# Performance work log

Measured on AMD Instinct MI355X. Metric: run time of the kernel, lower is better.

The kernel has to match this reference:

```python
"""Two layers of a bidirectional hybrid encoder trunk with parallel head groups.

Each layer: RMSNorm -> one combined input projection whose columns are split
among three token-mixer head groups that all read the same normalised input:
  A) bidirectional gated linear attention (GLA, chunked, low-rank per-key decay)
  B) bidirectional HGRN2 gated linear recurrence with state expansion and a
     learned per-layer forget-gate lower bound that grows with depth
  C) multi-head latent attention (low-rank q / kv latents, decoupled rotary key)
The three group outputs are concatenated over head groups and mapped by one
output projection, then a residual add; then RMSNorm -> SwiGLU FFN -> residual.
A final RMSNorm closes the trunk.

Inputs:  x (BATCH, SEQ, D_MODEL) float32, positions (BATCH, SEQ) int32, weights.
Output:  (BATCH, SEQ, D_MODEL).
"""
import jax, jax.numpy as jnp
from jax import lax
import numpy as np

D_MODEL = 2048
BATCH = 2
SEQ = 16384
DEPTH = 2

GLA_HEADS = 4
GLA_DK = 64
GLA_DV = 128
GLA_GATE_RANK = 16
GLA_GATE_TEMP = 16.0
HGRN_HEADS = 4
HGRN_DK = 128
HGRN_DV = 128
MLA_HEADS = 8
MLA_Q_RANK = 512
MLA_KV_RANK = 512
MLA_NOPE = 128
MLA_ROPE = 64
MLA_DV = 128
ROPE_THETA = 10000.0
GLA_WIDTH = GLA_HEADS * GLA_DV
HGRN_WIDTH = HGRN_HEADS * HGRN_DV
MLA_WIDTH = MLA_HEADS * MLA_DV
MIX_WIDTH = GLA_WIDTH + HGRN_WIDTH + MLA_WIDTH
IN_SPLITS = (
    GLA_HEADS * GLA_DK,
    GLA_HEADS * GLA_DK,
    GLA_WIDTH,
    GLA_GATE_RANK,
    GLA_GATE_RANK,
    GLA_WIDTH,
    HGRN_HEADS * HGRN_DK,
    HGRN_HEADS * HGRN_DK,
    HGRN_HEADS * HGRN_DK,
    HGRN_WIDTH,
    HGRN_WIDTH,
    MLA_Q_RANK,
    MLA_KV_RANK,
    MLA_ROPE,
)
D_IN = sum(IN_SPLITS)
D_FF = ((8 * D_MODEL // 3 + 255) // 256) * 256
CHUNK = 64
Q_BLOCK = 128
EPS = 1e-6


def rmsnorm(x, g):
    xf = x.astype(jnp.float32)
    y = xf * lax.rsqrt(jnp.mean(xf * xf, axis=-1, keepdims=True) + EPS) * g.astype(jnp.float32)
    return y.astype(x.dtype)


def to_heads(a, n_heads):
    b, t, _ = a.shape
    return a.reshape(b, t, n_heads, -1).transpose(0, 2, 1, 3).astype(jnp.float32)


def chunk_gated_scan(q, k, v, log_g):
    """S_t = diag(exp(log_g_t)) S_{t-1} + k_t^T v_t ; o_t = q_t S_t, chunkwise.
    q, k, log_g: (B, H, T, dk); v: (B, H, T, dv); float32."""
    b, h, t, dk = q.shape
    dv = v.shape[-1]
    n = t // CHUNK

    def to_chunks(a):
        return a.reshape(b, h, n, CHUNK, a.shape[-1]).transpose(2, 0, 1, 3, 4)

    qc, kc, vc = to_chunks(q), to_chunks(k), to_chunks(v)
    gc = jnp.cumsum(to_chunks(log_g), axis=3)
    mask = jnp.tril(jnp.ones((CHUNK, CHUNK), dtype=bool))

    def step(state, inp):
        q_, k_, v_, g_ = inp
        diff = g_[:, :, :, None, :] - g_[:, :, None, :, :]
        decay = jnp.exp(jnp.where(mask[:, :, None], diff, -jnp.inf))
        att = jnp.einsum('bhid,bhjd,bhijd->bhij', q_, k_, decay)
        o = (jnp.einsum('bhij,bhjv->bhiv', att, v_)
             + jnp.einsum('bhid,bhdv->bhiv', q_ * jnp.exp(g_), state))
        g_last = g_[:, :, -1:, :]
        k_dec = k_ * jnp.exp(g_last - g_)
        state = (state * jnp.exp(g_last[:, :, 0, :])[..., None]
                 + jnp.einsum('bhjd,bhjv->bhdv', k_dec, v_))
        return state, o

    s0 = jnp.zeros((b, h, dk, dv), jnp.float32)
    _, o = lax.scan(step, s0, (qc, kc, vc, gc))
    return o.transpose(1, 2, 0, 3, 4).reshape(b, h, t, dv)


def bidir_gated(q, k_f, k_b, v, lg_f, lg_b):
    def flip(a):
        return jnp.flip(a, axis=2)
    o_f = chunk_gated_scan(q, k_f, v, lg_f)
    o_b = flip(chunk_gated_scan(flip(q), flip(k_b), flip(v), flip(lg_b)))
    return o_f + o_b


def gated_out_norm(o, u_g, gain, n_heads):
    b, h, t, dv = o.shape
    o = o.transpose(0, 2, 1, 3)
    g = u_g.astype(jnp.float32).reshape(b, t, h, dv)
    return (rmsnorm(o, gain) * jax.nn.silu(g)).reshape(b, t, h * dv)


def gla_mixer(u_q, u_k, u_v, u_af, u_ab, u_g, gate_up, gate_bias, out_norm):
    q = to_heads(u_q, GLA_HEADS) * (GLA_DK ** -0.5)
    k = to_heads(u_k, GLA_HEADS)
    v = to_heads(u_v, GLA_HEADS)

    def log_decay(u_a, d):
        z = u_a.astype(jnp.float32) @ gate_up[d].astype(jnp.float32) + gate_bias[d].astype(jnp.float32)
        return to_heads(jax.nn.log_sigmoid(z) / GLA_GATE_TEMP, GLA_HEADS)

    o = bidir_gated(q, k, k, v, log_decay(u_af, 0), log_decay(u_ab, 1))
    return gated_out_norm(o, u_g, out_norm, GLA_HEADS).astype(u_q.dtype)


def hgrn2_mixer(u_q, u_ff, u_fb, u_i, u_g, lower_bound, out_norm):
    q = to_heads(jax.nn.silu(u_q.astype(jnp.float32)), HGRN_HEADS)
    v = to_heads(u_i, HGRN_HEADS)

    def gates(u_f, lb):
        z = to_heads(u_f, HGRN_HEADS)
        lb = lb.reshape(1, HGRN_HEADS, 1, HGRN_DK)
        key = (1.0 - lb) * jax.nn.sigmoid(-z)
        log_f = jnp.logaddexp(jnp.log(lb), jnp.log1p(-lb) + jax.nn.log_sigmoid(z))
        return key, log_f

    k_f, lf_f = gates(u_ff, lower_bound[0])
    k_b, lf_b = gates(u_fb, lower_bound[1])
    o = bidir_gated(q, k_f, k_b, v, lf_f, lf_b)
    return gated_out_norm(o, u_g, out_norm, HGRN_HEADS).astype(u_q.dtype)


def rope(x, cos, sin):
    x1, x2 = jnp.split(x, 2, axis=-1)
    return jnp.concatenate([x1 * cos - x2 * sin, x2 * cos + x1 * sin], axis=-1)


def mla_mixer(u_cq, u_ckv, u_kr, cos, sin, qa_norm, w_qb, kva_norm, w_kvb):
    b, t, _ = u_cq.shape
    dqk = MLA_NOPE + MLA_ROPE
    q = (rmsnorm(u_cq, qa_norm) @ w_qb).reshape(b, t, MLA_HEADS, dqk)
    q_rope = rope(q[..., MLA_NOPE:], cos[:, :, None, :], sin[:, :, None, :])
    q = jnp.concatenate([q[..., :MLA_NOPE], q_rope], axis=-1)
    kv = (rmsnorm(u_ckv, kva_norm) @ w_kvb).reshape(b, t, MLA_HEADS, MLA_NOPE + MLA_DV)
    k_rope = rope(u_kr, cos, sin)
    k = jnp.concatenate(
        [kv[..., :MLA_NOPE], jnp.broadcast_to(k_rope[:, :, None, :], (b, t, MLA_HEADS, MLA_ROPE))], axis=-1)
    kh = k.transpose(0, 2, 1, 3)
    vh = kv[..., MLA_NOPE:].transpose(0, 2, 1, 3)
    scale = dqk ** -0.5
    nb = t // Q_BLOCK
    qb = q.reshape(b, nb, Q_BLOCK, MLA_HEADS, dqk).transpose(1, 0, 3, 2, 4)

    def attend(qi):
        s = jnp.einsum('bhqd,bhkd->bhqk', qi, kh).astype(jnp.float32) * scale
        p = jax.nn.softmax(s, axis=-1).astype(vh.dtype)
        return jnp.einsum('bhqk,bhkd->bhqd', p, vh)

    o = lax.map(attend, qb)
    return o.transpose(1, 0, 3, 2, 4).reshape(b, t, MLA_WIDTH)


def swiglu(h, w1, w3, w2):
    return (jax.nn.silu(h @ w1) * (h @ w3)) @ w2


def setup_inputs(seed: int = 0) -> dict:
    key = jax.random.key(seed)
    ks = jax.random.split(key, 20)
    f32 = jnp.float32

    def nrm(k, shape, fan_in):
        return jax.random.normal(k, shape, f32) * (fan_in ** -0.5)

    def gain(k, shape):
        return 1.0 + 0.02 * jax.random.normal(k, shape, f32)

    x = jax.random.normal(ks[0], (BATCH, SEQ, D_MODEL), f32)
    offsets = jax.random.randint(ks[1], (BATCH, 1), 0, 4096)
    positions = (jnp.arange(SEQ, dtype=jnp.int32)[None, :] + offsets).astype(jnp.int32)
    return {
        "x": x,
        "positions": positions,
        "w_in": nrm(ks[2], (DEPTH, D_MODEL, D_IN), D_MODEL),
        "gla_gate_up": nrm(ks[3], (DEPTH, 2, GLA_GATE_RANK, GLA_HEADS * GLA_DK), GLA_GATE_RANK),
        "gla_gate_bias": 0.1 * jax.random.normal(ks[4], (DEPTH, 2, GLA_HEADS * GLA_DK), f32),
        "gla_out_norm": gain(ks[5], (DEPTH, GLA_DV)),
        "hgrn_lb_logits": 0.5 * jax.random.normal(ks[6], (2, DEPTH, HGRN_HEADS * HGRN_DK), f32),
        "hgrn_out_norm": gain(ks[7], (DEPTH, HGRN_DV)),
        "mla_qa_norm": gain(ks[8], (DEPTH, MLA_Q_RANK)),
        "mla_w_qb": nrm(ks[9], (DEPTH, MLA_Q_RANK, MLA_HEADS * (MLA_NOPE + MLA_ROPE)), MLA_Q_RANK),
        "mla_kva_norm": gain(ks[10], (DEPTH, MLA_KV_RANK)),
        "mla_w_kvb": nrm(ks[11], (DEPTH, MLA_KV_RANK, MLA_HEADS * (MLA_NOPE + MLA_DV)), MLA_KV_RANK),
        "w_out": nrm(ks[12], (DEPTH, MIX_WIDTH, D_MODEL), MIX_WIDTH),
        "norm_mix": gain(ks[13], (DEPTH, D_MODEL)),
        "norm_ffn": gain(ks[14], (DEPTH, D_MODEL)),
        "ffn_w1": nrm(ks[15], (DEPTH, D_MODEL, D_FF), D_MODEL),
        "ffn_w3": nrm(ks[16], (DEPTH, D_MODEL, D_FF), D_MODEL),
        "ffn_w2": nrm(ks[17], (DEPTH, D_FF, D_MODEL), D_FF),
        "norm_final": gain(ks[18], (D_MODEL,)),
    }


def reference(x, positions, w_in, gla_gate_up, gla_gate_bias, gla_out_norm, hgrn_lb_logits,
              hgrn_out_norm, mla_qa_norm, mla_w_qb, mla_kva_norm, mla_w_kvb, w_out,
              norm_mix, norm_ffn, ffn_w1, ffn_w3, ffn_w2, norm_final):
    inv_freq = 1.0 / (ROPE_THETA ** (jnp.arange(0, MLA_ROPE, 2, dtype=jnp.float32) / MLA_ROPE))
    ang = positions.astype(jnp.float32)[..., None] * inv_freq
    cos = jnp.cos(ang).astype(x.dtype)
    sin = jnp.sin(ang).astype(x.dtype)
    lb_cum = jnp.cumsum(jax.nn.softmax(hgrn_lb_logits.astype(jnp.float32), axis=1), axis=1)
    lower_bounds = lb_cum - lb_cum[:, :1]
    split_idx = np.cumsum(IN_SPLITS)[:-1].tolist()

    h = x
    for l in range(DEPTH):
        u = rmsnorm(h, norm_mix[l]) @ w_in[l]
        (gq, gk, gv, gaf, gab, gg, hq, hff, hfb, hi, hg, cq, ckv, kr) = jnp.split(u, split_idx, axis=-1)
        y_gla = gla_mixer(gq, gk, gv, gaf, gab, gg, gla_gate_up[l], gla_gate_bias[l], gla_out_norm[l])
        y_hgrn = hgrn2_mixer(hq, hff, hfb, hi, hg, lower_bounds[:, l], hgrn_out_norm[l])
        y_mla = mla_mixer(cq, ckv, kr, cos, sin, mla_qa_norm[l], mla_w_qb[l], mla_kva_norm[l], mla_w_kvb[l])
        mixed = jnp.concatenate([y_gla, y_hgrn, y_mla.astype(h.dtype)], axis=-1)
        h = h + mixed @ w_out[l]
        h = h + swiglu(rmsnorm(h, norm_ffn[l]), ffn_w1[l], ffn_w3[l], ffn_w2[l])
    return rmsnorm(h, norm_final)
```

## Files before the change

### kernel.hip

```cpp
#include <hip/hip_runtime.h>
#include <hip/hip_cooperative_groups.h>
#include <cstdint>
#include <cstdio>
namespace cg = cooperative_groups;
#ifndef PROBE_GEMM_REP
#define PROBE_GEMM_REP 1
#endif
#ifndef PROBE_SCAN_REP
#define PROBE_SCAN_REP 1
#endif
#ifndef PROBE_CVT_REP
#define PROBE_CVT_REP 1
#endif
#ifndef PROBE_ATT_REP
#define PROBE_ATT_REP 1
#endif
#ifndef PH_ATT
#define PH_ATT 1
#endif
#ifndef PH_S1
#define PH_S1 1
#endif
#ifndef PH_S2
#define PH_S2 1
#endif
#ifndef PH_S3
#define PH_S3 1
#endif
#ifndef PH_GEMM
#define PH_GEMM 63
#endif
#ifndef PH_MISC
#define PH_MISC 1
#endif

#define LAS __attribute__((address_space(3)))
typedef unsigned short bf16_t;
typedef short bf16x8 __attribute__((ext_vector_type(8)));
typedef short s16x4 __attribute__((ext_vector_type(4)));
typedef float f32x2 __attribute__((ext_vector_type(2)));
typedef float f32x4 __attribute__((ext_vector_type(4)));
typedef float f32x16 __attribute__((ext_vector_type(16)));
typedef unsigned u32x2 __attribute__((ext_vector_type(2)));
typedef unsigned u32x4 __attribute__((ext_vector_type(4)));

constexpr int NB = 2, T = 16384, M = NB * T, DM = 2048, DIN = 5216, DINP = 5376, DFF = 5632, DEPTH = 2;
constexpr int C_GQ = 0, C_GK = 256, C_GV = 512, C_GAF = 1024, C_GAB = 1040, C_GG = 1056, C_HQ = 1568, C_HFF = 2080, C_HFB = 2592, C_HI = 3104, C_HG = 3616,
              C_CQ = 4128, C_CKV = 4640, C_KR = 5152;
constexpr float EPS = 1e-6f;
constexpr int NCH = T / 64;
constexpr size_t MiB = 1048576;
constexpr size_t WS_WIN = 0, WS_WQB = 21 * MiB, WS_WKVB = WS_WQB + 3 * MiB / 2, WS_WOUT = WS_WKVB + 2 * MiB, WS_W13 = WS_WOUT + 8 * MiB, WS_W2 = WS_W13 + 44 * MiB;
constexpr size_t WS_XN = 99 * MiB, WS_U = 227 * MiB, WS_Q = 563 * MiB, WS_KN = 659 * MiB, WS_V = 723 * MiB, WS_KR = 787 * MiB, WS_SG = 791 * MiB, WS_SH = 855 * MiB,
                 WS_DG = 983 * MiB, WS_DH = 984 * MiB, WS_COS = 986 * MiB, WS_SIN = 990 * MiB, WS_LB = 994 * MiB, WS_BAR = 995 * MiB, WS_RSQ = WS_BAR + 4096, WS_END = 996 * MiB, WS_HB = WS_U, WS_HID = WS_U + 128 * MiB;
static_assert(WS_W2 + 22 * MiB <= WS_XN, "weights");
constexpr int LDS_BYTES = 131072;

struct KArgs { const void* in[19]; float* out; unsigned char* ws; };

__device__ __forceinline__ float bf2f(unsigned v) { return __uint_as_float(v << 16); }
__device__ __forceinline__ unsigned f2bf(float f) { unsigned u = __float_as_uint(f); return (u + 0x7fffu + ((u >> 16) & 1u)) >> 16; }
__device__ __forceinline__ unsigned pk2(float lo, float hi) { return f2bf(lo) | (f2bf(hi) << 16); }
typedef __bf16 bf16x2_t __attribute__((ext_vector_type(2)));
__device__ __forceinline__ unsigned cvt_pk_bf16(float lo, float hi) { f32x2 v = {lo, hi}; bf16x2_t b = __builtin_convertvector(v, bf16x2_t); return __builtin_bit_cast(unsigned, b); }
__device__ __forceinline__ float wave_sum(float v) {
#pragma unroll
    for (int o = 1; o < 64; o <<= 1) v += __shfl_xor(v, o);
    return v;
}
__device__ __forceinline__ unsigned char* opq(unsigned char* q) { asm volatile("" : "+s"(q)); return q; }
__device__ __forceinline__ int opaque_tid() { int t = threadIdx.x; asm volatile("" : "+v"(t)); return t; }
#define DBGF(ws_, cond_, bit_) do { if (cond_) atomicOr((unsigned*)((ws_) + WS_BAR) + 32, (unsigned)(bit_)); } while (0)
__device__ __forceinline__ bool badf(float v) { return !(fabsf(v) < 1e30f); }
__device__ __forceinline__ float sigmoid_(float z) { return 1.f / (1.f + __expf(-z)); }
__device__ __forceinline__ float silu_(float z) { return z * sigmoid_(z); }
__device__ __forceinline__ float logsigmoid_(float z) { return fminf(z, 0.f) - log1pf(__expf(-fabsf(z))); }
__device__ __forceinline__ void unpack8(bf16x8 v, float* f) {
#pragma unroll
    for (int e = 0; e < 8; ++e) f[e] = bf2f((unsigned)(unsigned short)v[e]);
}
__device__ __forceinline__ bf16x8 pack8(const float* f) {
    u32x4 w = {cvt_pk_bf16(f[0], f[1]), cvt_pk_bf16(f[2], f[3]), cvt_pk_bf16(f[4], f[5]), cvt_pk_bf16(f[6], f[7])};
    return __builtin_bit_cast(bf16x8, w);
}

namespace pg8 {
#define PG8_LAS __attribute__((address_space(3)))
constexpr int BM = 256, BK = 64, HALF = 128, HTB = HALF * BK * 2, STAGE_BYTES = 8 * HTB, NXCD = 8, WGM = 8;
__host__ __device__ __forceinline__ int lds_byte(int r, int c) { const int st = (r >> 4) * 2 + (c >> 5), rr = r & 15, cc = c & 31, ob = rr * 64 + cc * 2; return st * 1024 + (ob ^ (((ob >> 9) & 1) << 5)); }
__host__ __device__ __forceinline__ void stage_rc(int b, int& R, int& C) { const int st = b / 1024, sb = b % 1024, swz = sb ^ (((sb >> 9) & 1) << 5); R = (st >> 1) * 16 + swz / 64; C = (st & 1) * 32 + (swz % 64) / 2; }
__host__ __device__ __forceinline__ int perm32(int rho) { const int n = rho >> 4, i = rho & 15; return 8 * (i >> 2) + 4 * n + (i & 3); }
struct Unit { int pm, pn; };
struct Gemm { const bf16_t* A; const bf16_t* Bt; int M, N, K, lda, ldb; };
struct StaticOrder {
    int nM, nN, nwg, G, c;
    __host__ __device__ void init(int M_, int N_, int G_, int c_) { nM = M_ / BM; nN = N_ / BM; nwg = nM * nN; G = G_; c = c_; }
    __host__ __device__ bool next(int i, Unit& u) const {
        const long L = (long)i * G + c; if (L >= nwg) return false;
        int wgid = (int)L; { const int q = nwg / NXCD, r = nwg % NXCD, xcd = wgid % NXCD, off = wgid / NXCD; wgid = (xcd < r ? xcd * (q + 1) : r * (q + 1) + (xcd - r) * q) + off; }
        const int nig = WGM * nN, gid = wgid / nig, fm = gid * WGM, gsz = (nM - fm) < WGM ? (nM - fm) : WGM;
        u.pm = fm + ((wgid % nig) % gsz); u.pn = (wgid % nig) / gsz; return true;
    }
    __device__ __forceinline__ void a_ready(const Unit&) const {}
    __device__ __forceinline__ void done(const Unit&) const {}
};
template <class Epi, class Sched, bool ALIGN_EPI = false, bool SP2 = false>
__device__ __forceinline__ void gemm_phase(PG8_LAS unsigned char* lds, const Gemm g, const Sched& S, const Epi& E) {
    const int tid = opaque_tid(), wid = __builtin_amdgcn_readfirstlane(tid >> 6), lane = tid & 63, wr = wid >> 2, wc = wid & 3, fr = lane & 15, fq = lane >> 4;
    const int K = g.K, nt = K / BK;
    unsigned voffA[2], voffB[2];
#pragma unroll
    for (int i = 0; i < 2; ++i) { int R, C; stage_rc(tid * 16 + i * 8192, R, C); const int Rb = Epi::PERM ? ((R & ~31) + perm32(R & 31)) : R;
        voffA[i] = (unsigned)(R * g.lda + C) * 2u; voffB[i] = (unsigned)(Rb * g.ldb + C) * 2u; }
    const size_t kstep = (size_t)(BK * 2);
    const size_t hstepA = (size_t)HALF * g.lda * 2, hstepB = (size_t)HALF * g.ldb * 2;
    const size_t tstepA = 2 * hstepA, tstepB = 2 * hstepB;
    const unsigned ldsw = (unsigned)wid * 1024u;
    const int aoff = lds_byte(wr * 64 + fr, fq * 8), boff = lds_byte(wc * 32 + fr, fq * 8);
#define PG8_SA(b, h) (((b) * 2 + (h)) * HTB)
#define PG8_SB(b, h) ((4 + (b) * 2 + (h)) * HTB)
#define PG8_STAGE(bufoff, gbase, voff) do { _Pragma("unroll") for (int _i = 0; _i < 2; ++_i) \
        __builtin_amdgcn_global_load_lds((const unsigned*)((const char*)(gbase) + (voff)[_i]), (PG8_LAS unsigned*)(lds + (bufoff) + ldsw + _i * 8192), 16, 0, 0); } while (0)
#define PG8_LDA(dst, b, h) do { _Pragma("unroll") for (int m = 0; m < 4; ++m) _Pragma("unroll") for (int k = 0; k < 2; ++k) dst[m][k] = *(const PG8_LAS bf16x8*)(lds + PG8_SA(b, h) + aoff + m * 2048 + k * 1024); } while (0)
#define PG8_LDB(dst, b, h) do { _Pragma("unroll") for (int n = 0; n < 2; ++n) _Pragma("unroll") for (int k = 0; k < 2; ++k) dst[n][k] = *(const PG8_LAS bf16x8*)(lds + PG8_SB(b, h) + boff + n * 2048 + k * 1024); } while (0)
#define PG8_MMA(ai, bj, At, Bt) do { __builtin_amdgcn_s_setprio(1); _Pragma("unroll") for (int m = 0; m < 4; ++m) _Pragma("unroll") for (int n = 0; n < 2; ++n) _Pragma("unroll") for (int k = 0; k < 2; ++k) \
        acc[ai][bj][m][n] = __builtin_amdgcn_mfma_f32_16x16x32_bf16(Bt[n][k], At[m][k], acc[ai][bj][m][n], 0, 0, 0); __builtin_amdgcn_s_setprio(0); } while (0)
#define PG8_WAIT_V(n) asm volatile("s_waitcnt vmcnt(" #n ")" ::: "memory")
#define PG8_WAIT_L(n) asm volatile("s_waitcnt lgkmcnt(" #n ")" ::: "memory")
#define PG8_BAR __builtin_amdgcn_s_barrier()
// ... 287 lines not shown
#define SWAIT() do { if constexpr (SDEPTH == 2) asm volatile("s_waitcnt vmcnt(5)" ::: "memory"); else asm volatile("s_waitcnt vmcnt(0)" ::: "memory"); } while (0)
#define RESC(a) do { if (__any((a) < 1.f)) { if (hi == 0) al_l[r32] = (a); asm volatile("s_waitcnt lgkmcnt(0)" ::: "memory"); \
    _Pragma("unroll") for (int d = 0; d < 4; ++d) _Pragma("unroll") for (int r = 0; r < 16; ++r) o[d][r] *= al_l[crow(r, hi)]; } } while (0)
  f32x16 pA0, pA1, pB0, pB1; float mnA, mnB, alA, alB; bf16x8 pa0, pa1, pa2, pa3; const int NT = T / KVBLK;
  constexpr int SE = 0, SO = SDEPTH - 1;
  SLOAD(SE, 0); asm volatile("s_waitcnt vmcnt(0)" ::: "memory"); SWRITE(0, SE); __syncthreads();
  qkt(pA0, pA1, K_lds, qr, qL, r32, hi); partialSM(pA0, pA1, m_reg, mnA, alA);
  SLOAD(SO, KVBLK); if constexpr (SDEPTH == 2) { if (2 < NT) SLOAD(SE, 2 * KVBLK); }
  SWAIT(); SWRITE(1, SO); __syncthreads();
  for (int j = 1; j + 1 < NT; j += 2) {
    SBAR(); qkt(pB0, pB1, K_lds + SHM_K, qr, qL, r32, hi);
    finishSM(pA0, pA1, alA, l_reg, pa0, pa1, pa2, pa3); SBAR();
    SLOAD(SO, (j + SDEPTH) * KVBLK); SBAR();
    pv_d0(o, vb0, pa0, pa1, pa2, pa3); partialSM(pB0, pB1, m_reg, mnB, alB);
    __syncthreads(); SWAIT(); SWRITE(0, SE);
    RESC(alB); __syncthreads();
    SBAR(); qkt(pA0, pA1, K_lds, qr, qL, r32, hi);
    finishSM(pB0, pB1, alB, l_reg, pa0, pa1, pa2, pa3); SBAR();
    if (SDEPTH == 1 || j + 3 < NT) SLOAD(SE, (j + 1 + SDEPTH) * KVBLK); SBAR();
    pv_d0(o, vb0 + (int)SHM_V, pa0, pa1, pa2, pa3); partialSM(pA0, pA1, m_reg, mnA, alA);
    __syncthreads(); SWAIT(); SWRITE(1, SO);
    RESC(alA); __syncthreads();
  }
  SBAR(); qkt(pB0, pB1, K_lds + SHM_K, qr, qL, r32, hi);
  finishSM(pA0, pA1, alA, l_reg, pa0, pa1, pa2, pa3); SBAR();
  pv_d0(o, vb0, pa0, pa1, pa2, pa3); partialSM(pB0, pB1, m_reg, mnB, alB);
  __syncthreads(); RESC(alB);
  finishSM(pB0, pB1, alB, l_reg, pa0, pa1, pa2, pa3); SBAR();
  pv_d0(o, vb0 + (int)SHM_V, pa0, pa1, pa2, pa3);
  if (hi == 0) li_l[r32] = l_reg; asm volatile("s_waitcnt lgkmcnt(0)" ::: "memory");
  float rli[16];
#pragma unroll
  for (int r = 0; r < 16; ++r) rli[r] = __builtin_amdgcn_rcpf(li_l[crow(r, hi)]);
  bf16_t* Ow = Ob + (long)(wid * 32) * DM;
#pragma unroll
  for (int r = 0; r < 16; ++r) { int orow = crow(r, hi);
#pragma unroll
    for (int d0 = 0; d0 < 4; ++d0) Ow[(long)orow * DM + d0 * 32 + r32] = (bf16_t)f2bf(o[d0][r] * rli[r]); }
#undef SLOAD
#undef SWRITE
#undef SWAIT
#undef RESC
  __syncthreads();
}
}
namespace scan {
constexpr int LDT = 72;
constexpr int SC_G = 0, SC_K = 33792, SC_QT = SC_K + 17408, SC_QG = SC_QT + 17408, SC_VT = SC_QG + 17408, SC_P = SC_VT + 18432, SC_SEG = SC_P + 9216, SC_RSQ = SC_SEG + 4096,
              SC_END = SC_RSQ + 2048, SC_KDT = SC_QT;
static_assert(SC_END <= LDS_BYTES, "scan LDS");

template <int TYPE> struct Cfg { static constexpr int DK = TYPE ? 128 : 64, LDG = DK + 4, LDK_ = DK + 8, ND8 = DK / 8; };

template <int TYPE>
__device__ __forceinline__ void load_lg_k(const KArgs& a, int l, int h, int dir, size_t tok0, LAS unsigned char* lds, int tid) {
    unsigned char* const wsb = opq(a.ws);
    using C = Cfg<TYPE>;
    const bf16_t* u = (const bf16_t*)(wsb + WS_U);
    LAS float* G = (LAS float*)(lds + SC_G); LAS bf16_t* Kb = (LAS bf16_t*)(lds + SC_K);
    if constexpr (TYPE == 1) {
        const float* lbp = (const float*)(wsb + WS_LB) + (dir * DEPTH + l) * 512 + h * 128;
#pragma unroll
        for (int e2 = 0; e2 < 2; ++e2) { const int task = tid + 512 * e2, i = task >> 4, d8 = task & 15;
            const bf16x8 z8 = *(const bf16x8*)(u + (tok0 + i) * DINP + (dir ? C_HFB : C_HFF) + h * 128 + d8 * 8);
            float z[8], lg[8], kk[8]; unpack8(z8, z);
            const f32x4 lb0 = *(const f32x4*)(lbp + d8 * 8), lb1 = *(const f32x4*)(lbp + d8 * 8 + 4);
            const float lb[8] = {lb0[0], lb0[1], lb0[2], lb0[3], lb1[0], lb1[1], lb1[2], lb1[3]};
#pragma unroll
            for (int e = 0; e < 8; ++e) { const float sg = sigmoid_(fmaxf(z[e], -80.f)); lg[e] = __logf(lb[e] + (1.f - lb[e]) * sg); kk[e] = (1.f - lb[e]) * (1.f - sg); }
            *(LAS f32x4*)(G + i * C::LDG + d8 * 8) = (f32x4){lg[0], lg[1], lg[2], lg[3]}; *(LAS f32x4*)(G + i * C::LDG + d8 * 8 + 4) = (f32x4){lg[4], lg[5], lg[6], lg[7]};
            *(LAS bf16x8*)(Kb + i * C::LDK_ + d8 * 8) = pack8(kk); }
    } else {
        const int i = tid >> 3, d8 = tid & 7;
        const bf16_t* ur = u + (tok0 + i) * DINP;
        float ua[16]; unpack8(*(const bf16x8*)(ur + (dir ? C_GAB : C_GAF)), ua); unpack8(*(const bf16x8*)(ur + (dir ? C_GAB : C_GAF) + 8), ua + 8);
        const float* up = (const float*)a.in[3] + (size_t)((l * 2 + dir) * 16) * 256 + h * 64 + d8 * 8;
        const float* bs = (const float*)a.in[4] + (l * 2 + dir) * 256 + h * 64 + d8 * 8;
        f32x4 z0 = *(const f32x4*)bs, z1 = *(const f32x4*)(bs + 4);
#pragma unroll
        for (int r = 0; r < 16; ++r) { z0 += ua[r] * *(const f32x4*)(up + r * 256); z1 += ua[r] * *(const f32x4*)(up + r * 256 + 4); }
        f32x4 g0, g1;
#pragma unroll
        for (int e = 0; e < 4; ++e) { g0[e] = logsigmoid_(z0[e]) * (1.f / 16.f); g1[e] = logsigmoid_(z1[e]) * (1.f / 16.f); }
        *(LAS f32x4*)(G + i * C::LDG + d8 * 8) = g0; *(LAS f32x4*)(G + i * C::LDG + d8 * 8 + 4) = g1;
        *(LAS bf16x8*)(Kb + i * C::LDK_ + d8 * 8) = *(const bf16x8*)(ur + C_GK + h * 64 + d8 * 8);
    }
}
template <int TYPE>
__device__ __forceinline__ void cumsum_g(int dir, LAS unsigned char* lds, int tid) {
    using C = Cfg<TYPE>; constexpr int NSEG = 512 / C::DK, SEGL = 64 / NSEG;
    LAS float* G = (LAS float*)(lds + SC_G); LAS float* SG = (LAS float*)(lds + SC_SEG);
    const int d = tid % C::DK, seg = tid / C::DK;
    __syncthreads();
    float run = 0.f;
#pragma unroll
    for (int ii = 0; ii < SEGL; ++ii) { const int i = seg * SEGL + (dir ? SEGL - 1 - ii : ii); run += G[i * C::LDG + d]; G[i * C::LDG + d] = run; }
    SG[seg * 128 + d] = run;
    __syncthreads();
    float off = 0.f;
#pragma unroll
    for (int s = 0; s < NSEG; ++s) { const bool before = dir ? (s > seg) : (s < seg); if (before) off += SG[s * 128 + d]; }
#pragma unroll
    for (int ii = 0; ii < SEGL; ++ii) { const int i = seg * SEGL + ii; G[i * C::LDG + d] += off; }
    __syncthreads();
}
__device__ __forceinline__ void load_vT(const bf16_t* vsrc, LAS unsigned char* lds, int tid, unsigned char* wsd) {
    LAS bf16_t* VT = (LAS bf16_t*)(lds + SC_VT);
#pragma unroll
    for (int e2 = 0; e2 < 2; ++e2) { const int task = tid + 512 * e2, i = task & 63, v8 = task >> 6;
        const bf16x8 x = *(const bf16x8*)(vsrc + (size_t)i * DINP + v8 * 8);
#pragma unroll
        for (int e = 0; e < 8; ++e) { VT[(v8 * 8 + e) * LDT + i] = (bf16_t)x[e]; } }
}

template <int TYPE>
__device__ __forceinline__ void pass1_item(const KArgs& a, int l, int item, LAS unsigned char* lds) {
    unsigned char* const wsb = opq(a.ws);
    const int tid = opaque_tid();
    using C = Cfg<TYPE>; constexpr int DK = C::DK;
    const int c = item & (NCH - 1), dir = (item >> 8) & 1, h = (item >> 9) & 3, b = item >> 11;
    const size_t tok0 = (size_t)b * T + (size_t)c * 64;
    const bf16_t* u = (const bf16_t*)(wsb + WS_U);
    const int wid = tid >> 6, lane = tid & 63, fr = lane & 15, fq = lane >> 4;
    __syncthreads();
    load_lg_k<TYPE>(a, l, h, dir, tok0, lds, tid);
    load_vT(u + tok0 * DINP + (TYPE ? C_HI : C_GV) + h * 128, lds, tid, wsb);
    cumsum_g<TYPE>(dir, lds, tid);
    LAS float* G = (LAS float*)(lds + SC_G); LAS bf16_t* Kb = (LAS bf16_t*)(lds + SC_K); LAS bf16_t* KDT = (LAS bf16_t*)(lds + SC_KDT); LAS bf16_t* VT = (LAS bf16_t*)(lds + SC_VT);
    const int last = dir ? 0 : 63;
    float* Dout = (float*)(wsb + (TYPE ? WS_DH : WS_DG)) + (size_t)item * DK;
#pragma unroll
    for (int e2 = 0; e2 < DK / 64; ++e2) { const int task = tid + 512 * e2, i = task & 63, d8 = task >> 6;
        const f32x4 g0 = *(LAS f32x4*)(G + i * C::LDG + d8 * 8), g1 = *(LAS f32x4*)(G + i * C::LDG + d8 * 8 + 4);
        const f32x4 t0 = *(LAS f32x4*)(G + last * C::LDG + d8 * 8), t1 = *(LAS f32x4*)(G + last * C::LDG + d8 * 8 + 4);
        float kk[8]; unpack8(*(LAS bf16x8*)(Kb + i * C::LDK_ + d8 * 8), kk);
#pragma unroll
        for (int e = 0; e < 8; ++e) { const float gg = e < 4 ? g0[e] : g1[e - 4], tt = e < 4 ? t0[e] : t1[e - 4];
            KDT[(d8 * 8 + e) * LDT + i] = (bf16_t)f2bf(kk[e] * __expf(tt - gg)); }
        if (i == 0) { *(f32x4*)(Dout + d8 * 8) = (f32x4){__expf(t0[0]), __expf(t0[1]), __expf(t0[2]), __expf(t0[3])};
                      *(f32x4*)(Dout + d8 * 8 + 4) = (f32x4){__expf(t1[0]), __expf(t1[1]), __expf(t1[2]), __expf(t1[3])}; } }
    __syncthreads();
    bf16_t* ST = (bf16_t*)(wsb + (TYPE ? WS_SH : WS_SG)) + (size_t)item * 128 * DK;
    const bf16x8 b0 = *(LAS bf16x8*)(VT + (wid * 16 + fr) * LDT + fq * 8), b1 = *(LAS bf16x8*)(VT + (wid * 16 + fr) * LDT + 32 + fq * 8);
#pragma unroll
    for (int dt = 0; dt < DK / 16; ++dt) {
        const bf16x8 a0 = *(LAS bf16x8*)(KDT + (dt * 16 + fr) * LDT + fq * 8), a1 = *(LAS bf16x8*)(KDT + (dt * 16 + fr) * LDT + 32 + fq * 8);
        f32x4 acc = {0.f, 0.f, 0.f, 0.f};
        acc = __builtin_amdgcn_mfma_f32_16x16x32_bf16(a0, b0, acc, 0, 0, 0);
        acc = __builtin_amdgcn_mfma_f32_16x16x32_bf16(a1, b1, acc, 0, 0, 0);
        u32x2 w; w.x = cvt_pk_bf16(acc[0], acc[1]); w.y = cvt_pk_bf16(acc[2], acc[3]);
        *(u32x2*)(ST + (size_t)(wid * 16 + fr) * DK + dt * 16 + fq * 4) = w;
    }
}

struct P2Chain { bf16_t* st; const float* dp; size_t sstride; int dstride; int dir; };
__device__ __forceinline__ P2Chain p2_chain(unsigned char* wsb, int type, int E) {
    const int DK = type ? 128 : 64, IPI = 128 * DK;
    const int chain = E / IPI, e = E % IPI;
    P2Chain c; c.st = (bf16_t*)(wsb + (type ? WS_SH : WS_SG)) + (size_t)chain * NCH * IPI + e;
    c.dp = (const float*)(wsb + (type ? WS_DH : WS_DG)) + (size_t)chain * NCH * DK + (e % DK);
    c.sstride = (size_t)IPI; c.dstride = DK; c.dir = chain & 1; return c;
}
__device__ __forceinline__ void pass2_triple(const KArgs& a, int t) {
    unsigned char* const wsb = opq(a.ws);
    const P2Chain c0 = p2_chain(wsb, 1, t), c1 = p2_chain(wsb, 1, t + 131072), c2 = p2_chain(wsb, 0, t);
    float s0 = 0.f, s1 = 0.f, s2 = 0.f;
    unsigned short uA[3][4], uB[3][4]; float dA[3][4], dB[3][4];
#define P2_CI(c, s) ((c).dir ? NCH - 1 - (s) : (s))
#define P2_LOAD(U, D, sb) do { _Pragma("unroll") for (int k = 0; k < 4; ++k) { \
        const int i0_ = P2_CI(c0, (sb) + k), i1_ = P2_CI(c1, (sb) + k), i2_ = P2_CI(c2, (sb) + k); \
        U[0][k] = c0.st[(size_t)i0_ * c0.sstride]; D[0][k] = c0.dp[(size_t)i0_ * c0.dstride]; \
        U[1][k] = c1.st[(size_t)i1_ * c1.sstride]; D[1][k] = c1.dp[(size_t)i1_ * c1.dstride]; \
        U[2][k] = c2.st[(size_t)i2_ * c2.sstride]; D[2][k] = c2.dp[(size_t)i2_ * c2.dstride]; } } while (0)
#define P2_STEP(U, D, sb) do { _Pragma("unroll") for (int k = 0; k < 4; ++k) { \
        const int i0_ = P2_CI(c0, (sb) + k), i1_ = P2_CI(c1, (sb) + k), i2_ = P2_CI(c2, (sb) + k); \
        c0.st[(size_t)i0_ * c0.sstride] = (bf16_t)f2bf(s0); s0 = D[0][k] * s0 + bf2f(U[0][k]); \
        c1.st[(size_t)i1_ * c1.sstride] = (bf16_t)f2bf(s1); s1 = D[1][k] * s1 + bf2f(U[1][k]); \
        c2.st[(size_t)i2_ * c2.sstride] = (bf16_t)f2bf(s2); s2 = D[2][k] * s2 + bf2f(U[2][k]); } } while (0)
    P2_LOAD(uA, dA, 0);
#pragma unroll 1
    for (int sb = 0; sb < NCH; sb += 8) {
        P2_LOAD(uB, dB, sb + 4);
        P2_STEP(uA, dA, sb);
        if (sb + 8 < NCH) P2_LOAD(uA, dA, sb + 8);
        P2_STEP(uB, dB, sb + 4);
    }
#undef P2_CI
#undef P2_LOAD
#undef P2_STEP
}

template <int TYPE>
__device__ __forceinline__ void pass3_item(const KArgs& a, int l, int item, LAS unsigned char* lds) {
    unsigned char* const wsb = opq(a.ws);
    const int tid = opaque_tid();
    using C = Cfg<TYPE>; constexpr int DK = C::DK;
    const int c = item & (NCH - 1), h = (item >> 8) & 3, b = item >> 10;
    const size_t tok0 = (size_t)b * T + (size_t)c * 64;
    const bf16_t* u = (const bf16_t*)(wsb + WS_U);
    const int wid = tid >> 6, lane = tid & 63, fr = lane & 15, fq = lane >> 4;
    LAS float* G = (LAS float*)(lds + SC_G); LAS bf16_t* Kb = (LAS bf16_t*)(lds + SC_K); LAS bf16_t* QT = (LAS bf16_t*)(lds + SC_QT); LAS bf16_t* QG = (LAS bf16_t*)(lds + SC_QG);
    LAS bf16_t* VT = (LAS bf16_t*)(lds + SC_VT); LAS bf16_t* P = (LAS bf16_t*)(lds + SC_P); LAS float* RSQ = (LAS float*)(lds + SC_RSQ);
    __syncthreads();
    load_vT(u + tok0 * DINP + (TYPE ? C_HI : C_GV) + h * 128, lds, tid, wsb);
    f32x4 o[4];
#pragma unroll
    for (int it = 0; it < 4; ++it) o[it] = (f32x4){0.f, 0.f, 0.f, 0.f};
#pragma unroll 1
    for (int dir = 0; dir < 2; ++dir) {
        const int sitem = ((b * 4 + h) * 2 + dir) * NCH + c;
        const bf16_t* ST = (const bf16_t*)(wsb + (TYPE ? WS_SH : WS_SG)) + (size_t)sitem * 128 * DK + (size_t)(wid * 16 + fr) * DK + fq * 8;
        bf16x8 sf[DK / 32];
#pragma unroll
        for (int ks = 0; ks < DK / 32; ++ks) sf[ks] = *(const bf16x8*)(ST + ks * 32);
        if (dir) __syncthreads();
        load_lg_k<TYPE>(a, l, h, dir, tok0, lds, tid);
        cumsum_g<TYPE>(dir, lds, tid);
#pragma unroll
        for (int e2 = 0; e2 < DK / 64; ++e2) { const int task = tid + 512 * e2, i = task / C::ND8, d8 = task % C::ND8;
            const f32x4 g0 = *(LAS f32x4*)(G + i * C::LDG + d8 * 8), g1 = *(LAS f32x4*)(G + i * C::LDG + d8 * 8 + 4);
            const f32x4 m0 = *(LAS f32x4*)(G + 32 * C::LDG + d8 * 8), m1 = *(LAS f32x4*)(G + 32 * C::LDG + d8 * 8 + 4);
            float kk[8], qq[8], qt[8], qg[8]; unpack8(*(LAS bf16x8*)(Kb + i * C::LDK_ + d8 * 8), kk);
            unpack8(*(const bf16x8*)(u + (tok0 + i) * DINP + (TYPE ? C_HQ + h * 128 : C_GQ + h * 64) + d8 * 8), qq);
#pragma unroll
            for (int e = 0; e < 8; ++e) { const float gg = e < 4 ? g0[e] : g1[e - 4], gm = e < 4 ? m0[e] : m1[e - 4];
                const float q = TYPE ? silu_(qq[e]) : qq[e] * 0.125f;
                qt[e] = q * __expf(gg - gm); qg[e] = q * __expf(gg); kk[e] = kk[e] * __expf(gm - gg); }
            *(LAS bf16x8*)(QT + i * C::LDK_ + d8 * 8) = pack8(qt); *(LAS bf16x8*)(QG + i * C::LDK_ + d8 * 8) = pack8(qg); *(LAS bf16x8*)(Kb + i * C::LDK_ + d8 * 8) = pack8(kk); }
        __syncthreads();
        { const int it = wid >> 1;
#pragma unroll
          for (int jj = 0; jj < 2; ++jj) { const int jt = 2 * (wid & 1) + jj;
            f32x4 acc = {0.f, 0.f, 0.f, 0.f};
#pragma unroll
            for (int ks = 0; ks < DK / 32; ++ks) {
                const bf16x8 af = *(LAS bf16x8*)(QT + (it * 16 + fr) * C::LDK_ + ks * 32 + fq * 8), bfr = *(LAS bf16x8*)(Kb + (jt * 16 + fr) * C::LDK_ + ks * 32 + fq * 8);
                acc = __builtin_amdgcn_mfma_f32_16x16x32_bf16(af, bfr, acc, 0, 0, 0); }
#pragma unroll
            for (int r = 0; r < 4; ++r) { const int i = it * 16 + fq * 4 + r, j = jt * 16 + fr; const bool keep = dir ? (j >= i) : (j <= i);
                P[i * LDT + j] = (bf16_t)f2bf(keep ? acc[r] : 0.f); } } }
        __syncthreads();
        const bf16x8 vb0 = *(LAS bf16x8*)(VT + (wid * 16 + fr) * LDT + fq * 8), vb1 = *(LAS bf16x8*)(VT + (wid * 16 + fr) * LDT + 32 + fq * 8);
#pragma unroll
        for (int it = 0; it < 4; ++it) {
            const bf16x8 p0 = *(LAS bf16x8*)(P + (it * 16 + fr) * LDT + fq * 8), p1 = *(LAS bf16x8*)(P + (it * 16 + fr) * LDT + 32 + fq * 8);
            o[it] = __builtin_amdgcn_mfma_f32_16x16x32_bf16(p0, vb0, o[it], 0, 0, 0);
            o[it] = __builtin_amdgcn_mfma_f32_16x16x32_bf16(p1, vb1, o[it], 0, 0, 0);
#pragma unroll
            for (int ks = 0; ks < DK / 32; ++ks) { const bf16x8 af = *(LAS bf16x8*)(QG + (it * 16 + fr) * C::LDK_ + ks * 32 + fq * 8);
                o[it] = __builtin_amdgcn_mfma_f32_16x16x32_bf16(af, sf[ks], o[it], 0, 0, 0); }
        }
    }
#pragma unroll
    for (int it = 0; it < 4; ++it)
#pragma unroll
        for (int r = 0; r < 4; ++r) { float s = o[it][r] * o[it][r]; s += __shfl_xor(s, 1); s += __shfl_xor(s, 2); s += __shfl_xor(s, 4); s += __shfl_xor(s, 8);
            if (fr == 0) RSQ[wid * 64 + it * 16 + fq * 4 + r] = s; }
    __syncthreads();
    const float gain = ((const float*)a.in[TYPE ? 7 : 5])[l * 128 + wid * 16 + fr];
    bf16_t* mix = (bf16_t*)(wsb + WS_XN);
#pragma unroll
    for (int it = 0; it < 4; ++it)
#pragma unroll
        for (int r = 0; r < 4; ++r) { const int i = it * 16 + fq * 4 + r; float s = 0.f;
#pragma unroll
            for (int w = 0; w < 8; ++w) s += RSQ[w * 64 + i];
            const float rstd = rsqrtf(s * (1.f / 128.f) + EPS);
            const float gt = bf2f(u[(tok0 + i) * DINP + (TYPE ? C_HG : C_GG) + h * 128 + wid * 16 + fr]);
            const float yv = o[it][r] * rstd * gain * silu_(gt);
            mix[(tok0 + i) * DM + (TYPE ? 512 : 0) + h * 128 + wid * 16 + fr] = (bf16_t)f2bf(yv); }
}
}
__device__ __forceinline__ void rmsnorm_rows_bf16(const float* src, const float* gain, bf16_t* dst) {
    const int tid = opaque_tid(), lane = tid & 63, gw = blockIdx.x * 8 + (tid >> 6), ngw = gridDim.x * 8;
    for (int m = gw; m < M; m += ngw) {
        const f32x4* xr = (const f32x4*)(src + (size_t)m * DM) + lane;
        f32x4 v[8]; float s = 0.f;
#pragma unroll
        for (int j = 0; j < 8; ++j) { v[j] = xr[64 * j]; s += (v[j][0] * v[j][0] + v[j][1] * v[j][1]) + (v[j][2] * v[j][2] + v[j][3] * v[j][3]); }
        const float rstd = rsqrtf(wave_sum(s) * (1.f / DM) + EPS);
        u32x2* o8 = (u32x2*)(dst + (size_t)m * DM) + lane;
#pragma unroll
        for (int j = 0; j < 8; ++j) { const f32x4 g = ((const f32x4*)gain)[lane + 64 * j];
            u32x2 w; w.x = cvt_pk_bf16(v[j][0] * rstd * g[0], v[j][1] * rstd * g[1]); w.y = cvt_pk_bf16(v[j][2] * rstd * g[2], v[j][3] * rstd * g[3]); o8[64 * j] = w; }
    }
}
__device__ __forceinline__ void cast_rows_bf16(const float* src, bf16_t* dst, float* rsq) {
    const int tid = opaque_tid(), lane = tid & 63, gw = blockIdx.x * 8 + (tid >> 6), ngw = gridDim.x * 8;
    for (int m = gw; m < M; m += ngw) {
        const f32x4* xr = (const f32x4*)(src + (size_t)m * DM) + lane;
        f32x4 v[8]; float s = 0.f;
#pragma unroll
        for (int j = 0; j < 8; ++j) { v[j] = xr[64 * j]; s += (v[j][0] * v[j][0] + v[j][1] * v[j][1]) + (v[j][2] * v[j][2] + v[j][3] * v[j][3]); }
        s = wave_sum(s);
        if (lane == 0) rsq[m] = s;
// ... 248 lines not shown
```

Baseline: 15.68 ms.

## Prefetch scan-phase global loads early, swizzle V-transpose LDS layout, use fast math

In the chunked-scan kernels, the global loads for gate logits, keys, values and queries are issued up front into registers (both directions at once in the output phase) and written to LDS afterwards, so load latency overlaps the barriers and compute. The transposed V tile in LDS gets an XOR swizzle on the column index to reduce bank conflicts on the scattered transpose writes. The query activation (silu or scale) is computed once per chunk instead of once per direction. sigmoid and logsigmoid switch to hardware reciprocal and __logf, which lowers accuracy slightly; the extra prefetched registers may also reduce occupancy.

Measured after the change: 15.34 ms. -2.2%, faster.

```diff
diff --git a/kernel.hip b/kernel.hip
--- a/kernel.hip
+++ b/kernel.hip
@@ -72,9 +72,9 @@
 __device__ __forceinline__ int opaque_tid() { int t = threadIdx.x; asm volatile("" : "+v"(t)); return t; }
 #define DBGF(ws_, cond_, bit_) do { if (cond_) atomicOr((unsigned*)((ws_) + WS_BAR) + 32, (unsigned)(bit_)); } while (0)
 __device__ __forceinline__ bool badf(float v) { return !(fabsf(v) < 1e30f); }
-__device__ __forceinline__ float sigmoid_(float z) { return 1.f / (1.f + __expf(-z)); }
+__device__ __forceinline__ float sigmoid_(float z) { return __builtin_amdgcn_rcpf(1.f + __expf(-z)); }
 __device__ __forceinline__ float silu_(float z) { return z * sigmoid_(z); }
-__device__ __forceinline__ float logsigmoid_(float z) { return fminf(z, 0.f) - log1pf(__expf(-fabsf(z))); }
+__device__ __forceinline__ float logsigmoid_(float z) { return fminf(z, 0.f) - __logf(1.f + __expf(-fabsf(z))); }
 __device__ __forceinline__ void unpack8(bf16x8 v, float* f) {
 #pragma unroll
     for (int e = 0; e < 8; ++e) f[e] = bf2f((unsigned)(unsigned short)v[e]);
@@ -468,28 +468,38 @@
 
 template <int TYPE> struct Cfg { static constexpr int DK = TYPE ? 128 : 64, LDG = DK + 4, LDK_ = DK + 8, ND8 = DK / 8; };
 
+struct LgRaw { bf16x8 a0, a1, k; };
 template <int TYPE>
-__device__ __forceinline__ void load_lg_k(const KArgs& a, int l, int h, int dir, size_t tok0, LAS unsigned char* lds, int tid) {
-    unsigned char* const wsb = opq(a.ws);
+__device__ __forceinline__ LgRaw lg_issue(const bf16_t* u, int h, int dir, size_t tok0, int tid) {
+    LgRaw r;
+    if constexpr (TYPE == 1) {
+        const int i0 = tid >> 4, d8 = tid & 15, col = (dir ? C_HFB : C_HFF) + h * 128 + d8 * 8;
+        r.a0 = *(const bf16x8*)(u + (tok0 + i0) * DINP + col); r.a1 = *(const bf16x8*)(u + (tok0 + 32 + i0) * DINP + col); r.k = r.a0;
+    } else {
+        const int i = tid >> 3, d8 = tid & 7; const bf16_t* ur = u + (tok0 + i) * DINP;
+        r.a0 = *(const bf16x8*)(ur + (dir ? C_GAB : C_GAF)); r.a1 = *(const bf16x8*)(ur + (dir ? C_GAB : C_GAF) + 8); r.k = *(const bf16x8*)(ur + C_GK + h * 64 + d8 * 8);
+    }
+    return r;
+}
+template <int TYPE>
+__device__ __forceinline__ void lg_compute(const KArgs& a, unsigned char* wsb, int l, int h, int dir, const LgRaw& raw, LAS unsigned char* lds, int tid) {
     using C = Cfg<TYPE>;
-    const bf16_t* u = (const bf16_t*)(wsb + WS_U);
     LAS float* G = (LAS float*)(lds + SC_G); LAS bf16_t* Kb = (LAS bf16_t*)(lds + SC_K);
     if constexpr (TYPE == 1) {
         const float* lbp = (const float*)(wsb + WS_LB) + (dir * DEPTH + l) * 512 + h * 128;
-#pragma unroll
-        for (int e2 = 0; e2 < 2; ++e2) { const int task = tid + 512 * e2, i = task >> 4, d8 = task & 15;
-            const bf16x8 z8 = *(const bf16x8*)(u + (tok0 + i) * DINP + (dir ? C_HFB : C_HFF) + h * 128 + d8 * 8);
-            float z[8], lg[8], kk[8]; unpack8(z8, z);
-            const f32x4 lb0 = *(const f32x4*)(lbp + d8 * 8), lb1 = *(const f32x4*)(lbp + d8 * 8 + 4);
-            const float lb[8] = {lb0[0], lb0[1], lb0[2], lb0[3], lb1[0], lb1[1], lb1[2], lb1[3]};
+        const int d8 = tid & 15;
+        const f32x4 lb0 = *(const f32x4*)(lbp + d8 * 8), lb1 = *(const f32x4*)(lbp + d8 * 8 + 4);
+        const float lb[8] = {lb0[0], lb0[1], lb0[2], lb0[3], lb1[0], lb1[1], lb1[2], lb1[3]};
+#pragma unroll
+        for (int e2 = 0; e2 < 2; ++e2) { const int i = (tid >> 4) + 32 * e2;
+            float z[8], lg[8], kk[8]; unpack8(e2 ? raw.a1 : raw.a0, z);
 #pragma unroll
             for (int e = 0; e < 8; ++e) { const float sg = sigmoid_(fmaxf(z[e], -80.f)); lg[e] = __logf(lb[e] + (1.f - lb[e]) * sg); kk[e] = (1.f - lb[e]) * (1.f - sg); }
             *(LAS f32x4*)(G + i * C::LDG + d8 * 8) = (f32x4){lg[0], lg[1], lg[2], lg[3]}; *(LAS f32x4*)(G + i * C::LDG + d8 * 8 + 4) = (f32x4){lg[4], lg[5], lg[6], lg[7]};
             *(LAS bf16x8*)(Kb + i * C::LDK_ + d8 * 8) = pack8(kk); }
     } else {
         const int i = tid >> 3, d8 = tid & 7;
-        const bf16_t* ur = u + (tok0 + i) * DINP;
-        float ua[16]; unpack8(*(const bf16x8*)(ur + (dir ? C_GAB : C_GAF)), ua); unpack8(*(const bf16x8*)(ur + (dir ? C_GAB : C_GAF) + 8), ua + 8);
+        float ua[16]; unpack8(raw.a0, ua); unpack8(raw.a1, ua + 8);
         const float* up = (const float*)a.in[3] + (size_t)((l * 2 + dir) * 16) * 256 + h * 64 + d8 * 8;
         const float* bs = (const float*)a.in[4] + (l * 2 + dir) * 256 + h * 64 + d8 * 8;
         f32x4 z0 = *(const f32x4*)bs, z1 = *(const f32x4*)(bs + 4);
@@ -499,7 +509,7 @@
 #pragma unroll
         for (int e = 0; e < 4; ++e) { g0[e] = logsigmoid_(z0[e]) * (1.f / 16.f); g1[e] = logsigmoid_(z1[e]) * (1.f / 16.f); }
         *(LAS f32x4*)(G + i * C::LDG + d8 * 8) = g0; *(LAS f32x4*)(G + i * C::LDG + d8 * 8 + 4) = g1;
-        *(LAS bf16x8*)(Kb + i * C::LDK_ + d8 * 8) = *(const bf16x8*)(ur + C_GK + h * 64 + d8 * 8);
+        *(LAS bf16x8*)(Kb + i * C::LDK_ + d8 * 8) = raw.k;
     }
 }
 template <int TYPE>
@@ -520,13 +530,21 @@
     for (int ii = 0; ii < SEGL; ++ii) { const int i = seg * SEGL + ii; G[i * C::LDG + d] += off; }
     __syncthreads();
 }
-__device__ __forceinline__ void load_vT(const bf16_t* vsrc, LAS unsigned char* lds, int tid, unsigned char* wsd) {
+struct VRaw { bf16x8 x0, x1; };
+__device__ __forceinline__ VRaw vT_issue(const bf16_t* vsrc, int tid) {
+    const int i0 = tid >> 4, v8 = tid & 15; VRaw r;
+    r.x0 = *(const bf16x8*)(vsrc + (size_t)i0 * DINP + v8 * 8); r.x1 = *(const bf16x8*)(vsrc + (size_t)(32 + i0) * DINP + v8 * 8); return r;
+}
+__device__ __forceinline__ void vT_write(const VRaw& r, LAS unsigned char* lds, int tid) {
     LAS bf16_t* VT = (LAS bf16_t*)(lds + SC_VT);
-#pragma unroll
-    for (int e2 = 0; e2 < 2; ++e2) { const int task = tid + 512 * e2, i = task & 63, v8 = task >> 6;
-        const bf16x8 x = *(const bf16x8*)(vsrc + (size_t)i * DINP + v8 * 8);
-#pragma unroll
-        for (int e = 0; e < 8; ++e) { VT[(v8 * 8 + e) * LDT + i] = (bf16_t)x[e]; } }
+    const int v8 = tid & 15;
+#pragma unroll
+    for (int e2 = 0; e2 < 2; ++e2) { const int i = (tid >> 4) + 32 * e2; const bf16x8 x = e2 ? r.x1 : r.x0; const int pc = ((((i >> 3) ^ (v8 & 7)) << 3) | (i & 7));
+#pragma unroll
+        for (int e = 0; e < 8; ++e) VT[(v8 * 8 + e) * LDT + pc] = (bf16_t)x[e]; }
+}
+__device__ __forceinline__ bf16x8 vt_frag(LAS bf16_t* VT, int v, int c8) {
+    return *(LAS bf16x8*)(VT + v * LDT + ((c8 ^ ((v >> 3) & 7)) << 3));
 }
 
 template <int TYPE>
@@ -539,8 +557,8 @@
     const bf16_t* u = (const bf16_t*)(wsb + WS_U);
     const int wid = tid >> 6, lane = tid & 63, fr = lane & 15, fq = lane >> 4;
     __syncthreads();
-    load_lg_k<TYPE>(a, l, h, dir, tok0, lds, tid);
-    load_vT(u + tok0 * DINP + (TYPE ? C_HI : C_GV) + h * 128, lds, tid, wsb);
+    { const LgRaw raw = lg_issue<TYPE>(u, h, dir, tok0, tid); const VRaw vr = vT_issue(u + tok0 * DINP + (TYPE ? C_HI : C_GV) + h * 128, tid);
+      lg_compute<TYPE>(a, wsb, l, h, dir, raw, lds, tid); vT_write(vr, lds, tid); }
     cumsum_g<TYPE>(dir, lds, tid);
     LAS float* G = (LAS float*)(lds + SC_G); LAS bf16_t* Kb = (LAS bf16_t*)(lds + SC_K); LAS bf16_t* KDT = (LAS bf16_t*)(lds + SC_KDT); LAS bf16_t* VT = (LAS bf16_t*)(lds + SC_VT);
     const int last = dir ? 0 : 63;
@@ -557,7 +575,7 @@
                       *(f32x4*)(Dout + d8 * 8 + 4) = (f32x4){__expf(t1[0]), __expf(t1[1]), __expf(t1[2]), __expf(t1[3])}; } }
     __syncthreads();
     bf16_t* ST = (bf16_t*)(wsb + (TYPE ? WS_SH : WS_SG)) + (size_t)item * 128 * DK;
-    const bf16x8 b0 = *(LAS bf16x8*)(VT + (wid * 16 + fr) * LDT + fq * 8), b1 = *(LAS bf16x8*)(VT + (wid * 16 + fr) * LDT + 32 + fq * 8);
+    const bf16x8 b0 = vt_frag(VT, wid * 16 + fr, fq), b1 = vt_frag(VT, wid * 16 + fr, 4 + fq);
 #pragma unroll
     for (int dt = 0; dt < DK / 16; ++dt) {
         const bf16x8 a0 = *(LAS bf16x8*)(KDT + (dt * 16 + fr) * LDT + fq * 8), a1 = *(LAS bf16x8*)(KDT + (dt * 16 + fr) * LDT + 32 + fq * 8);
@@ -617,8 +635,19 @@
     const int wid = tid >> 6, lane = tid & 63, fr = lane & 15, fq = lane >> 4;
     LAS float* G = (LAS float*)(lds + SC_G); LAS bf16_t* Kb = (LAS bf16_t*)(lds + SC_K); LAS bf16_t* QT = (LAS bf16_t*)(lds + SC_QT); LAS bf16_t* QG = (LAS bf16_t*)(lds + SC_QG);
     LAS bf16_t* VT = (LAS bf16_t*)(lds + SC_VT); LAS bf16_t* P = (LAS bf16_t*)(lds + SC_P); LAS float* RSQ = (LAS float*)(lds + SC_RSQ);
+    const VRaw vr = vT_issue(u + tok0 * DINP + (TYPE ? C_HI : C_GV) + h * 128, tid);
+    bf16x8 qraw[DK / 64];
+#pragma unroll
+    for (int e2 = 0; e2 < DK / 64; ++e2) { const int task = tid + 512 * e2, i = task / C::ND8, d8 = task % C::ND8;
+        qraw[e2] = *(const bf16x8*)(u + (tok0 + i) * DINP + (TYPE ? C_HQ + h * 128 : C_GQ + h * 64) + d8 * 8); }
+    const LgRaw raw0 = lg_issue<TYPE>(u, h, 0, tok0, tid), raw1 = lg_issue<TYPE>(u, h, 1, tok0, tid);
     __syncthreads();
-    load_vT(u + tok0 * DINP + (TYPE ? C_HI : C_GV) + h * 128, lds, tid, wsb);
+    vT_write(vr, lds, tid);
+    float qf[DK / 64][8];
+#pragma unroll
+    for (int e2 = 0; e2 < DK / 64; ++e2) { unpack8(qraw[e2], qf[e2]);
+#pragma unroll
+        for (int e = 0; e < 8; ++e) qf[e2][e] = TYPE ? silu_(qf[e2][e]) : qf[e2][e] * 0.125f; }
     f32x4 o[4];
 #pragma unroll
     for (int it = 0; it < 4; ++it) o[it] = (f32x4){0.f, 0.f, 0.f, 0.f};
@@ -630,17 +659,18 @@
 #pragma unroll
         for (int ks = 0; ks < DK / 32; ++ks) sf[ks] = *(const bf16x8*)(ST + ks * 32);
         if (dir) __syncthreads();
-        load_lg_k<TYPE>(a, l, h, dir, tok0, lds, tid);
+        { LgRaw rw; rw.a0 = dir ? raw1.a0 : raw0.a0; rw.a1 = dir ? raw1.a1 : raw0.a1; rw.k = dir ? raw1.k : raw0.k; lg_compute<TYPE>(a, wsb, l, h, dir, rw, lds, tid); }
         cumsum_g<TYPE>(dir, lds, tid);
 #pragma unroll
         for (int e2 = 0; e2 < DK / 64; ++e2) { const int task = tid + 512 * e2, i = task / C::ND8, d8 = task % C::ND8;
             const f32x4 g0 = *(LAS f32x4*)(G + i * C::LDG + d8 * 8), g1 = *(LAS f32x4*)(G + i * C::LDG + d8 * 8 + 4);
             const f32x4 m0 = *(LAS f32x4*)(G + 32 * C::LDG + d8 * 8), m1 = *(LAS f32x4*)(G + 32 * C::LDG + d8 * 8 + 4);
             float kk[8], qq[8], qt[8], qg[8]; unpack8(*(LAS bf16x8*)(Kb + i * C::LDK_ + d8 * 8), kk);
-            unpack8(*(const bf16x8*)(u + (tok0 + i) * DINP + (TYPE ? C_HQ + h * 128 : C_GQ + h * 64) + d8 * 8), qq);
+#pragma unroll
+            for (int e = 0; e < 8; ++e) qq[e] = qf[e2][e];
 #pragma unroll
             for (int e = 0; e < 8; ++e) { const float gg = e < 4 ? g0[e] : g1[e - 4], gm = e < 4 ? m0[e] : m1[e - 4];
-                const float q = TYPE ? silu_(qq[e]) : qq[e] * 0.125f;
+                const float q = qq[e];
                 qt[e] = q * __expf(gg - gm); qg[e] = q * __expf(gg); kk[e] = kk[e] * __expf(gm - gg); }
             *(LAS bf16x8*)(QT + i * C::LDK_ + d8 * 8) = pack8(qt); *(LAS bf16x8*)(QG + i * C::LDK_ + d8 * 8) = pack8(qg); *(LAS bf16x8*)(Kb + i * C::LDK_ + d8 * 8) = pack8(kk); }
         __syncthreads();
@@ -656,7 +686,7 @@
             for (int r = 0; r < 4; ++r) { const int i = it * 16 + fq * 4 + r, j = jt * 16 + fr; const bool keep = dir ? (j >= i) : (j <= i);
                 P[i * LDT + j] = (bf16_t)f2bf(keep ? acc[r] : 0.f); } } }
         __syncthreads();
-        const bf16x8 vb0 = *(LAS bf16x8*)(VT + (wid * 16 + fr) * LDT + fq * 8), vb1 = *(LAS bf16x8*)(VT + (wid * 16 + fr) * LDT + 32 + fq * 8);
+        const bf16x8 vb0 = vt_frag(VT, wid * 16 + fr, fq), vb1 = vt_frag(VT, wid * 16 + fr, 4 + fq);
 #pragma unroll
         for (int it = 0; it < 4; ++it) {
             const bf16x8 p0 = *(LAS bf16x8*)(P + (it * 16 + fr) * LDT + fq * 8), p1 = *(LAS bf16x8*)(P + (it * 16 + fr) * LDT + 32 + fq * 8);
```
